# Kernel optimization log

Measured on AMD Instinct MI355X. Metric: run time of the kernel, lower is better.

Reference implementation:

```python
import math
import jax, jax.numpy as jnp
from jax import lax

D_MODEL = 1024
BATCH = 16
SEQ = 2048
DEPTH = 2

GRID_W = 64
CTX_LEN = 256
CONV_DIM = 512
CONV_W = 3
SSM_DIM = 512
SSM_GROUP = 16
SSM_GROUPS = SSM_DIM // SSM_GROUP
SSM_STATE = 64
DT_MIN = 1e-3
DT_MAX = 1e-1
N_HEADS = 8
N_KV_HEADS = 2
HEAD_DIM = 128
GQA_GROUP = N_HEADS // N_KV_HEADS
ATTN_DIM = N_HEADS * HEAD_DIM
KV_DIM = N_KV_HEADS * HEAD_DIM
Q_BLOCK = 128
ROPE_THETA = 10000.0
ATTN_SCALE = HEAD_DIM ** -0.5
N_BRANCH = 3
D_FF = 2816
LN_EPS = 1e-6
RMS_EPS = 1e-6
DEEPNORM_ALPHA = (2 * DEPTH) ** 0.25
DEEPNORM_BETA = (8 * DEPTH) ** -0.25
COL_SIZES = (KV_DIM, KV_DIM, SSM_DIM, ATTN_DIM, CONV_DIM, CONV_DIM, CONV_DIM, N_BRANCH * D_MODEL)
N_CTX_KEEP = 3
IN_COLS = sum(COL_SIZES)


def _layernorm(t):
    tf = t.astype(jnp.float32)
    mu = jnp.mean(tf, -1, keepdims=True)
    var = jnp.mean(jnp.square(tf - mu), -1, keepdims=True)
    return ((tf - mu) * lax.rsqrt(var + LN_EPS)).astype(t.dtype)


def _rmsnorm(t, g):
    tf = t.astype(jnp.float32)
    return (tf * lax.rsqrt(jnp.mean(tf * tf, -1, keepdims=True) + RMS_EPS)).astype(t.dtype) * g


def _modulate(t, shift, scale):
    return _layernorm(t) * (1.0 + scale) + shift


def _split_cols(z, n_groups):
    parts, off = [], 0
    for size in COL_SIZES[:n_groups]:
        parts.append(z[..., off:off + size])
        off += size
    return parts


def _dwconv(t, w):
    pad = CONV_W // 2
    n = t.shape[1]
    tp = jnp.pad(t, ((0, 0), (pad, pad), (0, 0)))
    out = tp[:, 0:n] * w[0]
    for k in range(1, CONV_W):
        out = out + tp[:, k:k + n] * w[k]
    return out


def _heads(t, n):
    return t.reshape(t.shape[:-1] + (n, HEAD_DIM))


def _axial_rope(rows):
    half = HEAD_DIM // 2
    inv_freq = 1.0 / (ROPE_THETA ** (jnp.arange(0, half, 2, dtype=jnp.float32) / half))
    row = jnp.repeat(jnp.arange(rows, dtype=jnp.float32), GRID_W)
    col = jnp.tile(jnp.arange(GRID_W, dtype=jnp.float32), rows)
    ang = jnp.concatenate([row[:, None] * inv_freq, col[:, None] * inv_freq], -1)
    return jnp.cos(ang), jnp.sin(ang)


def _apply_rope(t, cos, sin):
    tf = t.astype(jnp.float32).reshape(t.shape[:-1] + (HEAD_DIM // 2, 2))
    te, to = tf[..., 0], tf[..., 1]
    cs, sn = cos[:, None, :], sin[:, None, :]
    out = jnp.stack([te * cs - to * sn, te * sn + to * cs], -1)
    return out.reshape(t.shape).astype(t.dtype)


def _attend(q, k, v):
    b, tq = q.shape[:2]
    qg = q.reshape(b, tq, N_KV_HEADS, GQA_GROUP, HEAD_DIM)
    s = jnp.einsum('bqkgd,bskd->bkgqs', qg, k).astype(jnp.float32) * ATTN_SCALE
    p = jax.nn.softmax(s, axis=-1).astype(v.dtype)
    o = jnp.einsum('bkgqs,bskd->bqkgd', p, v)
    return o.reshape(b, tq, ATTN_DIM)


def _block_attention(q, k, v):
    b, n = q.shape[:2]
    qb = q.reshape(b, n // Q_BLOCK, Q_BLOCK, N_HEADS, HEAD_DIM).swapaxes(0, 1)
    o = lax.map(lambda blk: _attend(blk, k, v), qb)
    return o.swapaxes(0, 1).reshape(b, n, ATTN_DIM)


def _zoh(lam_re, lam_im, log_dt, b_re, b_im):
    lam = lax.complex(lam_re.astype(jnp.float32), lam_im.astype(jnp.float32))
    dt = jnp.exp(log_dt.astype(jnp.float32))[:, None]
    lam_bar = jnp.exp(lam * dt)
    bmat = lax.complex(b_re.astype(jnp.float32), b_im.astype(jnp.float32))
    b_bar = ((lam_bar - 1.0) / lam)[..., None] * bmat
    return lam_bar, b_bar


def _ssm_drive(u, b_bar):
    b, n = u.shape[:2]
    ug = u.astype(jnp.float32).reshape(b, n, SSM_GROUPS, SSM_GROUP).astype(jnp.complex64)
    return jnp.einsum('btgh,gph->tbgp', ug, b_bar)


def _diag_scan(lam_bar, bu, reverse):
    a = jnp.broadcast_to(lam_bar, (bu.shape[0], 1) + lam_bar.shape)

    def combine(left, right):
        a_l, b_l = left
        a_r, b_r = right
        return a_r * a_l, a_r * b_l + b_r

    _, s = lax.associative_scan(combine, (a, bu), reverse=reverse, axis=0)
    return s


def _ssm_readout(s, c_mat):
    n, b = s.shape[:2]
    return jnp.real(jnp.einsum('tbgp,ghp->btgh', s, c_mat)).reshape(b, n, SSM_DIM)


def _s5_mixer(u_lat, u_ctx, lam_re, lam_im, log_dt, b_re, b_im, c_re, c_im, ssm_d, need_ctx_out):
    y_lat = ssm_d * u_lat.astype(jnp.float32)
    y_ctx = ssm_d * u_ctx.astype(jnp.float32) if need_ctx_out else None
    for d, reverse in enumerate((False, True)):
        lam_bar, b_bar = _zoh(lam_re[d], lam_im[d], log_dt[d], b_re[d], b_im[d])
        c_mat = lax.complex(c_re[d].astype(jnp.float32), c_im[d].astype(jnp.float32))
        s_ctx = _diag_scan(lam_bar, _ssm_drive(u_ctx, b_bar), reverse)
        s_end = s_ctx[0] if reverse else s_ctx[-1]
        first = -1 if reverse else 0
        bu_lat = _ssm_drive(u_lat, b_bar).at[first].add(lam_bar * s_end)
        s_lat = _diag_scan(lam_bar, bu_lat, reverse)
        y_lat = y_lat + _ssm_readout(s_lat, c_mat)
        if need_ctx_out:
            y_ctx = y_ctx + _ssm_readout(s_ctx, c_mat)
    return y_lat.astype(u_lat.dtype), (y_ctx.astype(u_ctx.dtype) if need_ctx_out else None)


def _glu(y, w_glu):
    a, g = jnp.split(jax.nn.gelu(y) @ w_glu, 2, axis=-1)
    return a * jax.nn.sigmoid(g)


def _merge(gate_logits, y_conv, y_ssm, y_attn):
    g_conv, g_ssm, g_attn = jnp.split(jax.nn.sigmoid(gate_logits), N_BRANCH, axis=-1)
    return g_conv * y_conv + g_ssm * y_ssm + g_attn * y_attn


def _token_mixer(h_lat, h_ctx, cos, sin, w_in, conv_w, w_conv_out,
                 lam_re, lam_im, log_dt, b_re, b_im, c_re, c_im, ssm_d, w_glu,
                 q_norm_g, k_norm_g, w_attn_out, w_o, need_ctx_out):
    n_ctx_groups = len(COL_SIZES) if need_ctx_out else N_CTX_KEEP
    z_lat = h_lat @ w_in
    z_ctx = h_ctx @ w_in[:, :sum(COL_SIZES[:n_ctx_groups])]
    k_l, v_l, u_l, q_l, ax_l, bg_l, cg_l, gt_l = _split_cols(z_lat, len(COL_SIZES))
    ctx_parts = _split_cols(z_ctx, n_ctx_groups)
    k_c, v_c, u_c = ctx_parts[:N_CTX_KEEP]

    k_c = _rmsnorm(_heads(k_c, N_KV_HEADS), k_norm_g)
    v_c = _heads(v_c, N_KV_HEADS)
    k_l = _apply_rope(_rmsnorm(_heads(k_l, N_KV_HEADS), k_norm_g), cos, sin)
    q_l = _apply_rope(_rmsnorm(_heads(q_l, N_HEADS), q_norm_g), cos, sin)
    k_all = jnp.concatenate([k_c, k_l], axis=1)
    v_all = jnp.concatenate([v_c, _heads(v_l, N_KV_HEADS)], axis=1)
    attn_lat = _block_attention(q_l, k_all, v_all) @ w_attn_out

    s5_lat, s5_ctx = _s5_mixer(u_l, u_c, lam_re, lam_im, log_dt, b_re, b_im, c_re, c_im, ssm_d, need_ctx_out)
    ssm_lat = _glu(s5_lat, w_glu)

    conv_lat = (bg_l * _dwconv(cg_l * ax_l, conv_w)) @ w_conv_out

    out_lat = _merge(gt_l, conv_lat, ssm_lat, attn_lat) @ w_o
    if not need_ctx_out:
        return out_lat, None

    q_c, ax_c, bg_c, cg_c, gt_c = ctx_parts[N_CTX_KEEP:]
    q_c = _rmsnorm(_heads(q_c, N_HEADS), q_norm_g)
    attn_ctx = _attend(q_c, k_c, v_c) @ w_attn_out
    ssm_ctx = _glu(s5_ctx, w_glu)
    conv_ctx = (bg_c * _dwconv(cg_c * ax_c, conv_w)) @ w_conv_out
    out_ctx = _merge(gt_c, conv_ctx, ssm_ctx, attn_ctx) @ w_o
    return out_lat, out_ctx


def _conv_ffn(h, w_up, conv_w, conv_b, w_down):
    u, v = jnp.split(h @ w_up, 2, axis=-1)
    return (jax.nn.gelu(_dwconv(u, conv_w) + conv_b) * v) @ w_down


def _post_norm(res, update, g, b):
    return _layernorm(DEEPNORM_ALPHA * res + update) * g + b


def setup_inputs(seed: int = 0) -> dict:
    key = jax.random.key(seed)
    keys = iter(jax.random.split(key, 40))

    def nrm(shape, std):
        return std * jax.random.normal(next(keys), shape, dtype=jnp.float32)

    L, D = DEPTH, D_MODEL
    G, P, H = SSM_GROUPS, SSM_STATE, SSM_GROUP
    lam_re = -0.5 + nrm((L, 2, G, P), 0.01)
    lam_im = jnp.pi * jnp.arange(P, dtype=jnp.float32) + nrm((L, 2, G, P), 0.01)
    log_dt = jax.random.uniform(next(keys), (L, 2, G), jnp.float32, math.log(DT_MIN), math.log(DT_MAX))
    return {
        'x': nrm((BATCH, SEQ, D), 1.0),
        'c': nrm((BATCH, D), 1.0),
        'ctx': nrm((BATCH, CTX_LEN, D), 1.0),
        'c_ctx': nrm((D,), 1.0),
        'w_mod': nrm((L, D, 6 * D), 0.5 * D ** -0.5),
        'b_mod': nrm((L, 6 * D), 0.02),
        'w_in': nrm((L, D, IN_COLS), D ** -0.5),
        'conv_w': nrm((L, CONV_W, CONV_DIM), CONV_W ** -0.5),
        'w_conv_out': nrm((L, CONV_DIM, D), CONV_DIM ** -0.5),
        'ssm_lam_re': lam_re,
        'ssm_lam_im': lam_im,
        'ssm_log_dt': log_dt,
        'ssm_b_re': nrm((L, 2, G, P, H), (2 * H) ** -0.5),
        'ssm_b_im': nrm((L, 2, G, P, H), (2 * H) ** -0.5),
        'ssm_c_re': nrm((L, 2, G, H, P), 0.5),
        'ssm_c_im': nrm((L, 2, G, H, P), 0.5),
        'ssm_d': nrm((L, SSM_DIM), 1.0),
        'w_glu': nrm((L, SSM_DIM, 2 * D), SSM_DIM ** -0.5),
        'q_norm_g': 1.0 + nrm((L, HEAD_DIM), 0.02),
        'k_norm_g': 1.0 + nrm((L, HEAD_DIM), 0.02),
        'w_attn_out': nrm((L, ATTN_DIM, D), ATTN_DIM ** -0.5),
        'w_o': nrm((L, D, D), DEEPNORM_BETA * D ** -0.5),
        'ln1_g': 1.0 + nrm((L, D), 0.02),
        'ln1_b': nrm((L, D), 0.02),
        'ffn_w_up': nrm((L, D, 2 * D_FF), D ** -0.5),
        'ffn_conv_w': nrm((L, CONV_W, D_FF), CONV_W ** -0.5),
        'ffn_conv_b': nrm((L, D_FF), 0.02),
        'ffn_w_down': nrm((L, D_FF, D), DEEPNORM_BETA * D_FF ** -0.5),
        'ln2_g': 1.0 + nrm((L, D), 0.02),
        'ln2_b': nrm((L, D), 0.02),
    }


def reference(x, c, ctx, c_ctx, w_mod, b_mod, w_in, conv_w, w_conv_out,
              ssm_lam_re, ssm_lam_im, ssm_log_dt, ssm_b_re, ssm_b_im, ssm_c_re, ssm_c_im, ssm_d, w_glu,
              q_norm_g, k_norm_g, w_attn_out, w_o, ln1_g, ln1_b,
              ffn_w_up, ffn_conv_w, ffn_conv_b, ffn_w_down, ln2_g, ln2_b):
    rows = x.shape[1] // GRID_W
    cos, sin = _axial_rope(rows)
    sc = jax.nn.silu(c)
    sc_ctx = jax.nn.silu(c_ctx)
    for i in range(DEPTH):
        last = i == DEPTH - 1
        mod_lat = (sc @ w_mod[i] + b_mod[i])[:, None, :]
        mod_ctx = sc_ctx @ w_mod[i] + b_mod[i]
        sh1, sc1, g1, sh2, sc2, g2 = jnp.split(mod_lat, 6, axis=-1)
        csh1, csc1, cg1, csh2, csc2, cg2 = jnp.split(mod_ctx, 6, axis=-1)

        m_lat, m_ctx = _token_mixer(
            _modulate(x, sh1, sc1), _modulate(ctx, csh1, csc1), cos, sin,
            w_in[i], conv_w[i], w_conv_out[i],
            ssm_lam_re[i], ssm_lam_im[i], ssm_log_dt[i], ssm_b_re[i], ssm_b_im[i],
            ssm_c_re[i], ssm_c_im[i], ssm_d[i], w_glu[i],
            q_norm_g[i], k_norm_g[i], w_attn_out[i], w_o[i], not last)
        x = _post_norm(x, g1 * m_lat, ln1_g[i], ln1_b[i])
        f_lat = _conv_ffn(_modulate(x, sh2, sc2), ffn_w_up[i], ffn_conv_w[i], ffn_conv_b[i], ffn_w_down[i])
# ... rest of the reference not shown
```

## Files before the change

### kernel.hip

```cpp
#include <hip/hip_runtime.h>
#include <hip/hip_cooperative_groups.h>
#include <cstdio>
#include <cstdint>
namespace cg = cooperative_groups;

#ifndef PROBE_MASK
#define PROBE_MASK 0
#endif
#ifndef MK_MULTI
#define MK_MULTI 0
#endif

#define LAS __attribute__((address_space(3)))
typedef unsigned short bf16_t;
typedef short bf16x8 __attribute__((ext_vector_type(8)));
typedef short s16x4 __attribute__((ext_vector_type(4)));
typedef float f32x4 __attribute__((ext_vector_type(4)));
typedef float f32x2 __attribute__((ext_vector_type(2)));
typedef float f32x16 __attribute__((ext_vector_type(16)));
typedef unsigned u32x4 __attribute__((ext_vector_type(4)));
typedef unsigned u32x2 __attribute__((ext_vector_type(2)));

constexpr int D = 1024, NBATCH = 16, SEQ = 2048, CTX = 256, DEPTH = 2;
constexpr int HBT = 8;
constexpr int ML = HBT * SEQ, MC = HBT * CTX, MH = ML + MC;
constexpr int INC = 6656, DFF = 2816, SEQA = SEQ + CTX;
constexpr int NCH = SEQA / 16, A2R = 2048;
constexpr float LN_EPS = 1e-6f, RMS_EPS = 1e-6f;
constexpr float DN_ALPHA = 1.4142135623730951f;

constexpr size_t MiB = 1u << 20;
constexpr size_t WS_MODV = 1 * MiB;
constexpr size_t WS_ROPE = 2 * MiB;
constexpr size_t WS_LP = 3 * MiB;
constexpr size_t WS_KT = 5 * MiB;
constexpr size_t WS_EB = 8 * MiB;
constexpr size_t WS_TR = 16 * MiB;
constexpr size_t WS_CTXRES = 32 * MiB;
constexpr size_t WS_WB = 48 * MiB;
constexpr size_t WS_H = 86 * MiB;
constexpr size_t WS_BIG = 158 * MiB;
constexpr size_t WS_KB = WS_BIG, WS_VB = WS_KB + 9 * MiB, WS_QO = WS_VB + 9 * MiB, WS_AX = WS_QO + 36 * MiB, WS_BG = WS_AX + 18 * MiB,
                 WS_CG = WS_BG + 18 * MiB, WS_GT = WS_CG + 18 * MiB, WS_A2 = WS_GT + 108 * MiB, WS_MIX_END = WS_A2 + 64 * MiB;
constexpr size_t WS_E2 = WS_MIX_END;
constexpr size_t WS_O2 = WS_E2 + 36 * MiB;
constexpr size_t WS_MG = WS_E2;

constexpr size_t WS_FACT = WS_H + 72 * MiB  , WS_FSB = WS_FACT + 198 * MiB, WS_FEND = WS_FSB + 10 * MiB;
static_assert(WS_FEND <= 512 * MiB, "ws map");
constexpr size_t WS_UV = WS_BIG, WS_ACT = WS_UV + 198 * MiB, WS_SB = WS_ACT + 99 * MiB, WS_END = WS_SB + 5 * MiB;
static_assert(WS_O2 + 36 * MiB <= 512 * MiB && WS_END <= 512 * MiB, "ws map");
constexpr size_t WO_IN = 0, WO_CO = WO_IN + (size_t)INC * D, WO_GLU = WO_CO + (size_t)D * 512, WO_AO = WO_GLU + (size_t)2048 * 512,
                 WO_O = WO_AO + (size_t)D * D, WO_UP = WO_O + (size_t)D * D, WO_DN = WO_UP + (size_t)2 * DFF * D, WO_END = WO_DN + (size_t)D * DFF;
static_assert(WO_END * 2 <= 38 * MiB, "weights");

constexpr int LDS_BYTES = 131072 + 1024 + 8192;

__device__ __forceinline__ unsigned opq(unsigned v) { asm volatile("" : "+s"(v)); return v; }
#define WSP(off) (ws + ((size_t)opq((unsigned)((off) >> 20)) << 20))
__device__ __forceinline__ unsigned cvt_pk_bf16(float lo, float hi) { unsigned r; asm volatile("v_cvt_pk_bf16_f32 %0, %1, %2" : "=v"(r) : "v"(lo), "v"(hi)); return r; }
__device__ __forceinline__ float bflo(unsigned w) { return __uint_as_float(w << 16); }
__device__ __forceinline__ float bfhi(unsigned w) { return __uint_as_float(w & 0xffff0000u); }
__device__ __forceinline__ float sigm(float x) { return __builtin_amdgcn_rcpf(1.0f + __builtin_amdgcn_exp2f(-1.4426950408889634f * x)); }
__device__ __forceinline__ float gelu_t(float x) { const float e = __builtin_amdgcn_exp2f(x * fmaf(x * x, -0.10294324f, -2.3022082f)); return x * __builtin_amdgcn_rcpf(1.0f + e); }
__device__ __forceinline__ float wave_sum(float v) {
#pragma unroll
    for (int o = 1; o < 64; o <<= 1) v += __shfl_xor(v, o);
    return v;
// ... 230 lines not shown
            if (MODE == 1) {
                const int c = u.pn * 128 + colw; u32x4 gtv[4], mgv[4];
#pragma unroll
                for (int m = 0; m < 4; ++m) { const int r = r0 + m * 16; gtv[m] = *(const u32x4*)(GT + (size_t)r * 3072 + 1024 + c); mgv[m] = *(const u32x4*)(MG + (size_t)r * 1024 + c); }
                asm volatile("s_waitcnt vmcnt(0)" ::: "memory");
#pragma unroll
                for (int m = 0; m < 4; ++m) { const int r = r0 + m * 16; float gt[8], mg[8], o[8]; unpack8(gtv[m], gt); unpack8(mgv[m], mg);
                    const f32x4 a0 = acc[ai][0][m][0], a1 = acc[ai][0][m][1], g0 = acc[ai][1][m][0], g1 = acc[ai][1][m][1];
#pragma unroll
                    for (int j = 0; j < 4; ++j) { o[j] = mg[j] + gt[j] * a0[j] * sigm(g0[j]); o[4 + j] = mg[4 + j] + gt[4 + j] * a1[j] * sigm(g1[j]); }
                    *(u32x4*)(MG + (size_t)r * 1024 + c) = pack8(o); }
            } else {
                u32x4 gtv[4][2], mgv[4][2];
#pragma unroll
                for (int m = 0; m < 4; ++m)
#pragma unroll
                    for (int bj = 0; bj < 2; ++bj) { const int r = r0 + m * 16, c = u.pn * 256 + bj * HALF + colw;
                        gtv[m][bj] = *(const u32x4*)(GT + (size_t)r * 3072 + (MODE == 0 ? 0 : 2048) + c);
                        if (MODE == 2) mgv[m][bj] = *(const u32x4*)(MG + (size_t)r * 1024 + c); }
                asm volatile("s_waitcnt vmcnt(0)" ::: "memory");
#pragma unroll
                for (int m = 0; m < 4; ++m)
#pragma unroll
                    for (int bj = 0; bj < 2; ++bj) { const int r = r0 + m * 16, c = u.pn * 256 + bj * HALF + colw; float gt[8], mg[8], o[8];
                        unpack8(gtv[m][bj], gt); if (MODE == 2) unpack8(mgv[m][bj], mg);
                        const f32x4 a0 = acc[ai][bj][m][0], a1 = acc[ai][bj][m][1];
#pragma unroll
                        for (int j = 0; j < 4; ++j) { o[j] = (MODE == 2 ? mg[j] : 0.f) + gt[j] * a0[j]; o[4 + j] = (MODE == 2 ? mg[4 + j] : 0.f) + gt[4 + j] * a1[j]; }
                        *(u32x4*)(MG + (size_t)r * 1024 + c) = pack8(o); }
            }
        }
    }
};
struct EpiRes {
    static constexpr bool PERM = false;
    const float *resL, *resC; float *outL, *outC; const float* gate;
    int hb, mlr;
    __device__ __forceinline__ void operator()(AccRef acc, const Unit& u, int wr, int wc, int fr, int fq) const {
        const bool lat = u.pm < mlr / BM;
        const float* res = lat ? resL : resC; float* out = lat ? outL : outC;
        const int col0 = u.pn * BM + wc * 32 + 4 * fq;
        const int bidx = lat ? hb + ((u.pm * BM) >> 11) : 16;
        const float* gp = gate + (size_t)bidx * 6144 + col0; f32x4 gv[2][2];
#pragma unroll
        for (int bj = 0; bj < 2; ++bj)
#pragma unroll
            for (int n = 0; n < 2; ++n) gv[bj][n] = *(const f32x4*)(gp + bj * HALF + n * 16);
#pragma unroll
        for (int ai = 0; ai < 2; ++ai) {
            const int r0 = u.pm * BM + ai * HALF + wr * 64 + fr; f32x4 rv[4][2][2];
#pragma unroll
            for (int m = 0; m < 4; ++m) { const int r = r0 + m * 16; const size_t off = (size_t)(lat ? r : r - mlr) * 1024 + col0;
#pragma unroll
                for (int bj = 0; bj < 2; ++bj)
#pragma unroll
                    for (int n = 0; n < 2; ++n) rv[m][bj][n] = *(const f32x4*)(res + off + bj * HALF + n * 16); }
            asm volatile("s_waitcnt vmcnt(0)" ::: "memory");
#pragma unroll
            for (int m = 0; m < 4; ++m) { const int r = r0 + m * 16; const size_t off = (size_t)(lat ? r : r - mlr) * 1024 + col0;
#pragma unroll
                for (int bj = 0; bj < 2; ++bj)
#pragma unroll
                    for (int n = 0; n < 2; ++n) *(f32x4*)(out + off + bj * HALF + n * 16) = rv[m][bj][n] * DN_ALPHA + gv[bj][n] * acc[ai][bj][m][n]; }
        }
    }
};
__device__ __forceinline__ float dpp_ror1(float x) { return __int_as_float(__builtin_amdgcn_mov_dpp(__float_as_int(x), 0x121, 0xf, 0xf, false)); }
__device__ __forceinline__ float dpp_rol1(float x) { return __int_as_float(__builtin_amdgcn_mov_dpp(__float_as_int(x), 0x12F, 0xf, 0xf, false)); }
struct EpiUp {
    static constexpr bool PERM = true;
    bf16_t* ACTp; float* SB; const float* fw; const float* fb; LAS float* xl;
    __device__ __forceinline__ void operator()(AccRef acc, const Unit& u, int wr, int wc, int fr, int fq) const {
        const int blk_col = wc * 32 + 8 * fq;
#pragma unroll
        for (int ai = 0; ai < 2; ++ai) { const int blk = ai * 2 + wr;
            if (fr == 0) {
#pragma unroll
                for (int n = 0; n < 2; ++n)
#pragma unroll
                    for (int j = 0; j < 4; ++j) xl[blk * 128 + blk_col + 4 * n + j] = acc[ai][0][0][n][j]; }
            if (fr == 15) {
#pragma unroll
                for (int n = 0; n < 2; ++n)
#pragma unroll
                    for (int j = 0; j < 4; ++j) xl[512 + blk * 128 + blk_col + 4 * n + j] = acc[ai][0][3][n][j]; } }
        asm volatile("s_waitcnt lgkmcnt(0)" ::: "memory"); __builtin_amdgcn_s_barrier(); asm volatile("" ::: "memory");
        const int acol0 = u.pn * 128 + blk_col;
        float w0[8], w1[8], w2[8], bb[8];
#pragma unroll
        for (int q = 0; q < 8; ++q) { w0[q] = fw[acol0 + q]; w1[q] = fw[DFF + acol0 + q]; w2[q] = fw[2 * DFF + acol0 + q]; bb[q] = fb[acol0 + q]; }
#pragma unroll
        for (int ai = 0; ai < 2; ++ai) { const int blk = ai * 2 + wr;
#pragma unroll
            for (int m = 0; m < 4; ++m) {
                const int rt = ai * HALF + wr * 64 + m * 16 + fr;
                float o[8];
#pragma unroll
// ... 152 lines not shown
    for (int d0 = 0; d0 < 4; ++d0) Ow[orow * (unsigned)LDO + (unsigned)(d0 * 32 + r32e)] = (bf16_t)(cvt_pk_bf16(o[d0][r] * rli[r], 0.f) & 0xffffu); }
  __syncthreads();
#undef LD8
#undef SLOAD
#undef SWRITE
#undef SWAIT
#undef RESC
}
}

struct Args { const float* in[30]; float* out; unsigned char* ws; int ph_lo, ph_hi; };

__device__ __forceinline__ void transpose_item(const float* W, int K, int N, bf16_t* WT, int k0, int n0, int dst_row0, LAS float* scr, int lane) {
    float wv[32];
#pragma unroll
    for (int i = 0; i < 32; ++i) { const int kk = 2 * i + (lane >> 5); wv[i] = W[(size_t)(k0 + kk) * N + n0 + (lane & 31)]; }
#pragma unroll
    for (int i = 0; i < 32; ++i) { const int kk = 2 * i + (lane >> 5); scr[kk * 33 + (lane & 31)] = wv[i]; }
    asm volatile("s_waitcnt lgkmcnt(0)" ::: "memory");
    const int c = lane & 7;
#pragma unroll
    for (int j = 0; j < 4; ++j) { const int n = (lane >> 3) + 8 * j; const LAS float* s = scr + (8 * c) * 33 + n;
        u32x4 o; o.x = cvt_pk_bf16(s[0 * 33], s[1 * 33]); o.y = cvt_pk_bf16(s[2 * 33], s[3 * 33]); o.z = cvt_pk_bf16(s[4 * 33], s[5 * 33]); o.w = cvt_pk_bf16(s[6 * 33], s[7 * 33]);
        *(u32x4*)(WT + (size_t)(dst_row0 + n) * K + k0 + 8 * c) = o; }
    asm volatile("s_waitcnt lgkmcnt(0)" ::: "memory");
}
__device__ __forceinline__ int up_row(int n0) { return n0 < DFF ? (n0 >> 7) * 256 + (n0 & 127) : ((n0 - DFF) >> 7) * 256 + 128 + ((n0 - DFF) & 127); }
__device__ __forceinline__ int glu_row(int n0) { return n0 < 1024 ? (n0 >> 7) * 256 + (n0 & 127) : ((n0 - 1024) >> 7) * 256 + 128 + ((n0 - 1024) & 127); }

__device__ __forceinline__ void ld_row(f32x4 (&v)[4], const float* src, int lane) {
#pragma unroll
    for (int q = 0; q < 4; ++q) v[q] = *(const f32x4*)(src + lane * 4 + 256 * q);
}
__device__ __forceinline__ void ln_stats(f32x4 (&v)[4], float& rstd) {
    float s = 0.f;
#pragma unroll
    for (int q = 0; q < 4; ++q) s += (v[q][0] + v[q][1]) + (v[q][2] + v[q][3]);
    const float mean = wave_sum(s) * (1.f / D); float s2 = 0.f;
#pragma unroll
    for (int q = 0; q < 4; ++q) { v[q] = v[q] - mean; s2 += (v[q][0] * v[q][0] + v[q][1] * v[q][1]) + (v[q][2] * v[q][2] + v[q][3] * v[q][3]); }
    rstd = rsqrtf(wave_sum(s2) * (1.f / D) + LN_EPS);
}
__device__ __forceinline__ void ln_mod_regs(f32x4 (&v)[4], const float* shift, const float* scale, bf16_t* dst, int lane, bool ok) {
    float rstd; ln_stats(v, rstd);
    if (ok) {
#pragma unroll
        for (int q = 0; q < 4; ++q) { const int c = lane * 4 + 256 * q; const f32x4 sc = *(const f32x4*)(scale + c), sh = *(const f32x4*)(shift + c);
            const f32x4 y = v[q] * rstd * (sc + 1.0f) + sh; u32x2 w; w.x = cvt_pk_bf16(y[0], y[1]); w.y = cvt_pk_bf16(y[2], y[3]); *(u32x2*)(dst + c) = w; }
    }
}
__device__ __forceinline__ void post_norm_regs(f32x4 (&v)[4], float* rx, const float* lg, const float* lb, bool do_mod, const float* shift, const float* scale, bf16_t* dst, int lane, bool ok) {
    float rstd; ln_stats(v, rstd);
#pragma unroll
    for (int q = 0; q < 4; ++q) { const int c = lane * 4 + 256 * q; v[q] = v[q] * rstd * *(const f32x4*)(lg + c) + *(const f32x4*)(lb + c); if (ok) *(f32x4*)(rx + c) = v[q]; }
    if (do_mod) ln_mod_regs(v, shift, scale, dst, lane, ok);
}

#define XB_TMO      128
#define XB_XCNT(j)  (256  + 64 * (j))
#define XB_XSUB(j)  (1280 + 64 * (j))
#define XB_XGEN(j)  (2304 + 64 * (j))
#define XB_TOP      3328
#define XB_TOPGEN   3392
#define XCD_BAR_WORDS 3456
#define XB_SPIN_CAP (1u << 18)

__device__ __forceinline__ unsigned xb_ld(unsigned* p)              { return __hip_atomic_load(p, __ATOMIC_RELAXED, __HIP_MEMORY_SCOPE_AGENT); }
__device__ __forceinline__ unsigned xb_add(unsigned* p, unsigned v) { return __hip_atomic_fetch_add(p, v, __ATOMIC_RELAXED, __HIP_MEMORY_SCOPE_AGENT); }
__device__ __forceinline__ unsigned xb_xcc_id() { return (unsigned)__builtin_amdgcn_s_getreg((3 << 11) | 20) & 0xFu; }
#define XB_SPIN(cond, bar) do { unsigned _sp = 0; while (cond) { __builtin_amdgcn_s_sleep(1); \
    if ((++_sp & 255u) == 0u) { if (xb_ld(&(bar)[XB_TMO])) break; if (_sp > XB_SPIN_CAP) { atomicAdd(&(bar)[XB_TMO], 1u); break; } } } } while (0)

struct XcdBarrier {
    unsigned* bar; unsigned x;
    volatile LAS unsigned* st;
};

__device__ __forceinline__ XcdBarrier xcd_barrier_post(unsigned* bar, volatile LAS unsigned* st) {
    XcdBarrier b; b.bar = bar; b.x = xb_xcc_id(); b.st = st;
    if (threadIdx.x == 0) (void)xb_add(&bar[XB_XCNT(b.x)], 1u);
    return b;
}
__device__ __forceinline__ void xcd_barrier_complete(unsigned* bar, unsigned x, unsigned& nloc, unsigned& nx) {
    const unsigned G = gridDim.x * gridDim.y * gridDim.z;
    unsigned sum, cnt, mine, sp = 0u;
    for (;;) {
        sum = 0u; cnt = 0u; mine = 0u;
// ... 16 lines not shown
        if (nloc == 0u) { xcd_barrier_complete(bar, b.x, nloc, nx); b.st[0] = nloc; b.st[1] = nx; }
        const unsigned old = xb_add(&bar[XB_XSUB(b.x)], 1u);
        const unsigned gen = old / nloc;
        if (old + 1u == (gen + 1u) * nloc) {
            __builtin_amdgcn_fence(__ATOMIC_RELEASE, "agent");
            asm volatile("s_waitcnt vmcnt(0)" ::: "memory");
            const unsigned og = xb_add(&bar[XB_TOP], 1u);
            const unsigned tg = og / nx;
            if (og + 1u == (tg + 1u) * nx) xb_add(&bar[XB_TOPGEN], 1u);
            else XB_SPIN(xb_ld(&bar[XB_TOPGEN]) == tg, bar);
            __builtin_amdgcn_fence(__ATOMIC_ACQUIRE, "agent");
            xb_add(&bar[XB_XGEN(b.x)], 1u);
            asm volatile("s_waitcnt vmcnt(0)" ::: "memory");
        } else {
            XB_SPIN(xb_ld(&bar[XB_XGEN(b.x)]) == gen, bar);
            __builtin_amdgcn_fence(__ATOMIC_ACQUIRE, "agent");
            asm volatile("s_waitcnt vmcnt(0)" ::: "memory");
        }
    }
    __syncthreads();
}


    typedef const __attribute__((address_space(4))) unsigned char* kptr_t;
#define PH_LOCALS \
    unsigned lz_ = 0u; asm volatile("" : "+v"(lz_)); const int lane = (int)__builtin_amdgcn_mbcnt_hi(~0u, __builtin_amdgcn_mbcnt_lo(~0u, lz_)); \
    int G = G0; asm volatile("" : "+s"(G)); int bx = bx0; asm volatile("" : "+s"(bx)); int wave = wave0; asm volatile("" : "+s"(wave)); \
    const int NGW = G * 8; const long NGT = (long)G * 512; (void)NGW; (void)NGT; const int tid = wave * 64 + lane; \
    const int gw = bx * 8 + wave; const long gt = (long)bx * 512 + tid; (void)gw; (void)gt; (void)lane; \
    __attribute__((address_space(1))) unsigned char* ws_ = (__attribute__((address_space(1))) unsigned char*)a.ws; asm volatile("" : "+s"(ws_)); unsigned char* const ws = (unsigned char*)ws_; \
    kptr_t kp = (kptr_t)__builtin_amdgcn_kernarg_segment_ptr(); asm volatile("" : "+s"(kp)); (void)kp;
#define INP(k) ((const float*)(*(const __attribute__((address_space(1))) float* const __attribute__((address_space(4)))*)(kp + 8 * (k))))
#define MODV ((float*)WSP(WS_MODV))
#define ROPEC ((float*)WSP(WS_ROPE))
#define ROPES (ROPEC + 2048 * 64)
#define LP ((f32x2*)WSP(WS_LP))
#define KT ((float*)WSP(WS_KT))
#define EBm ((bf16_t*)WSP(WS_EB))
#define TRm ((bf16_t*)WSP(WS_TR))
#define CTXRES ((float*)WSP(WS_CTXRES))
#define WB ((bf16_t*)WSP(WS_WB))
#define Hb ((bf16_t*)WSP(WS_H + (size_t)hf * 36 * MiB))
#define HbF ((bf16_t*)WSP(WS_H))
#define KB ((bf16_t*)WSP(WS_KB))
#define VB ((bf16_t*)WSP(WS_VB))
#define QO ((bf16_t*)WSP(WS_QO))
#define AX ((bf16_t*)WSP(WS_AX))
#define BGb ((bf16_t*)WSP(WS_BG))
#define CGb ((bf16_t*)WSP(WS_CG))
#define GT ((bf16_t*)WSP(WS_GT))
#define A2 ((bf16_t*)WSP(WS_A2))
#define E2 ((bf16_t*)WSP(WS_E2))
#define MG ((bf16_t*)WSP(WS_MG))
#define O2 ((bf16_t*)WSP(WS_O2))
#define CV ((bf16_t*)WSP(WS_H + (size_t)hf * 36 * MiB))
#define Yb ((bf16_t*)WSP(WS_H + (size_t)hf * 36 * MiB + 18 * MiB))
#define UV ((bf16_t*)WSP(WS_UV))
#define ACT ((bf16_t*)WSP(WS_ACT))
#define SBF ((float*)WSP(WS_FSB))
#define ACTF ((bf16_t*)WSP(WS_FACT))
#define x_in INP(0)
#define c_in INP(1)
#define ctx_in INP(2)
#define cctx_in INP(3)
#define modL (MODV + (size_t)layer * 17 * 6144)
#define EBl (EBm + (size_t)layer * 32 * 256 * 256)
// ... 17 lines not shown
                        if (r < I_IN) { W = INP(6) + (size_t)layer * D * INC; K = D; N = INC; WT = (bf16_t*)(WSP(WS_WB + WO_IN * 2)); }
                        else if ((r -= I_IN) < I_CO) { W = INP(8) + (size_t)layer * 512 * D; K = 512; N = D; WT = (bf16_t*)(WSP(WS_WB + WO_CO * 2)); }
                        else if ((r -= I_CO) < I_GLU) { W = INP(17) + (size_t)layer * 512 * 2048; K = 512; N = 2048; WT = (bf16_t*)(WSP(WS_WB + WO_GLU * 2)); glu = true; }
                        else if ((r -= I_GLU) < I_AO) { W = INP(20) + (size_t)layer * D * D; K = D; N = D; WT = (bf16_t*)(WSP(WS_WB + WO_AO * 2)); }
                        else if ((r -= I_AO) < I_O) { W = INP(21) + (size_t)layer * D * D; K = D; N = D; WT = (bf16_t*)(WSP(WS_WB + WO_O * 2)); }
                        else if ((r -= I_O) < I_UP) { W = INP(24) + (size_t)layer * D * 2 * DFF; K = D; N = 2 * DFF; WT = (bf16_t*)(WSP(WS_WB + WO_UP * 2)); upw = true; }
                        else { r -= I_UP; W = INP(27) + (size_t)layer * DFF * D; K = DFF; N = D; WT = (bf16_t*)(WSP(WS_WB + WO_DN * 2)); }
                        const int nblk = N / 32, kb = r / nblk, nb = r % nblk, n0 = 32 * nb;
                        transpose_item(W, K, N, WT, 64 * kb, n0, glu ? glu_row(n0) : (upw ? up_row(n0) : n0), scr, lane);
                    }
                    } { PH_LOCALS
                    for (long i = gt; i < 32L * 256 * 32; i += NGT) {
                        const int k8 = (int)(i & 31), n = (int)((i >> 5) & 255), g = (int)(i >> 13);
                        const int tau = n >> 4, h = n & 15, tp = k8 >> 1, h0 = (k8 & 1) * 8; float o[8];
                        const float* kf = KT + ((((size_t)layer * 2 + 0) * 32 + g) * 16) * 256; const float* kr = KT + ((((size_t)layer * 2 + 1) * 32 + g) * 16) * 256;
#pragma unroll
                        for (int j = 0; j < 8; ++j) { const int hp = h0 + j; float v = 0.f;
                            if (tp <= tau) v += kf[(tau - tp) * 256 + h * 16 + hp];
                            if (tp >= tau) v += kr[(tp - tau) * 256 + h * 16 + hp];
                            if (tp == tau && hp == h) v += INP(16)[layer * 512 + g * 16 + h];
                            o[j] = v; }
                        *(u32x4*)(TRm + (((size_t)layer * 32 + g) * 256 + n) * 512 + k8 * 8) = pack8(o);
                    } }
}
__device__ __forceinline__ int hrow_of(int m) {
    if (m < NBATCH * SEQ) { const int b = m >> 11, t = m & 2047; return (b >> 3) * MH + (b & 7) * SEQ + t; }
    const int mc = m - NBATCH * SEQ, b = mc >> 8, t = mc & 255; return (b >> 3) * MH + ML + (b & 7) * CTX + t;
}
template <int layer, int hf>
__device__ __forceinline__ void g_phase(const Args& a, LAS unsigned char* lds, const int G0, const int bx0, const int wave0) {
    constexpr bool last = (layer == DEPTH - 1);
    { PH_LOCALS
        pg8::Gemm g{MG, (bf16_t*)(WSP(WS_WB + WO_O * 2))}; pg8::Order S; S.init((last ? ML : MH) / 256, 4, G, hf == 0 ? G - 1 - bx : bx);
        pg8::EpiRes E{resL0, resC0, outL, outC, modL + 2048, hf * HBT, ML}; pg8::gemm_phase<D, D, D>(lds, g, S, E, tid);
    }
}
template <int layer, int hf>
__device__ __forceinline__ void layer_half(const Args& a, LAS unsigned char* lds, unsigned char* lds_raw, int& ph, const XcdBarrier& xbar, const int G0, const int bx0, const int wave0) {
    constexpr bool last = (layer == DEPTH - 1);
            RUNP(3) {
                if (hf == 1) g_phase<layer, 0>(a, lds, G0, bx0, wave0);
                PH_LOCALS
                pg8::Gemm g{Hb, (bf16_t*)(WSP(WS_WB + WO_IN * 2))}; pg8::Order S;
                if (!last) S.init(MH / 256, INC / 256, G, bx); else { S.init(ML / 256, INC / 256, G, bx); S.xM0 = ML / 256; S.xNN = 4; S.xcnt = (MC / 256) * 4; }
                pg8::EpiIn E{ws, INP(18) + layer * 128, INP(19) + layer * 128, (LAS float*)(lds + 131072 + 1024)};
                pg8::gemm_phase<D, D, D>(lds, g, S, E, tid);
            }
            SEAM();
            RUNP(4) {
                for (int L = bx0; L < 256; L += G0) {
                    const int g = L >> 3, bl = L & 7;
                    { PH_LOCALS pg8::Gemm g1{A2, EBl}; pg8::OneUnit S{L, g}; pg8::EpiSsm1 E{E2}; pg8::gemm_phase<512, 256, 256>(lds, g1, S, E, tid); }
                    asm volatile("s_waitcnt vmcnt(0)" ::: "memory");
                    { PH_LOCALS
                    if (wave < 2) { const int d = wave, p = lane;
                        unsigned* base = (unsigned*)(A2 + ((size_t)(g * A2R + bl * 256) * 512 + 256 + d * 128 + p * 2));
                        const unsigned* ebase = (const unsigned*)(E2 + ((size_t)(g * A2R + bl * 256) * 256 + d * 128 + p * 2));
                        const f32x2 l16 = LP[((((size_t)layer * 2 + d) * 32 + g) * 64 + p) * 18 + 16];
                        float sr = 0.f, si = 0.f;
#pragma unroll 1
                        for (int i0 = 0; i0 < NCH; i0 += 48) {
                            unsigned e[48];
#pragma unroll
                            for (int j = 0; j < 48; ++j) { const int i = i0 + j; const int c = d == 0 ? i : (i < 16 ? 15 - i : 159 - i); e[j] = ebase[(size_t)c * 128]; }
#pragma unroll
                            for (int j = 0; j < 48; ++j) { const int i = i0 + j; const int c = d == 0 ? i : (i < 16 ? 15 - i : 159 - i);
                                base[(size_t)c * 256] = cvt_pk_bf16(sr, si);
// ... 30 lines not shown
                        if (ok[j]) *(u32x4*)(CV + offs[j]) = pack8(o); }
                } }
            }
            RUNP(5) {
                { PH_LOCALS
                const int v = (G % 8 == 0) ? (bx % 8) * (G / 8) + bx / 8 : bx;
                const int nun = 512 + (last ? 0 : 64);
                for (int un = v; un < nun; un += G) {
                    if (un < 512) { const int pr = un >> 5, w = un & 31, bl = pr >> 1, kvh = pr & 1, h = kvh * 4 + (w >> 3), qb = w & 7;
                        bf16_t* Qb = QO + (size_t)(bl * 2048 + qb * 256) * 1024 + h * 128;
                        att::attn_dense_body(Qb, KB + (size_t)bl * SEQA * 256 + kvh * 128, VB + (size_t)bl * SEQA * 256 + kvh * 128, O2 + (Qb - QO), SEQA, (char*)lds_raw, tid, wave);
                    } else { const int w = un - 512, bl = w >> 3, h = w & 7, kvh = h >> 2;
                        bf16_t* Qb = QO + (size_t)(ML + bl * 256) * 1024 + h * 128;
                        att::attn_dense_body(Qb, KB + (size_t)bl * SEQA * 256 + kvh * 128, VB + (size_t)bl * SEQA * 256 + kvh * 128, O2 + (Qb - QO), CTX, (char*)lds_raw, tid, wave);
                    }
                } }
            }
            SEAM();
            RUNP(7) {
                const int nMm = (last ? ML : MH) / 256;
                { PH_LOCALS pg8::Gemm g{CV, (bf16_t*)(WSP(WS_WB + WO_CO * 2))}; pg8::Order S; S.init(nMm, 4, G, bx); pg8::EpiMerge<0> E{ws}; pg8::gemm_phase<512, 512, 512>(lds, g, S, E, tid); }
                asm volatile("s_waitcnt vmcnt(0)" ::: "memory"); asm volatile("s_waitcnt vmcnt(0)" ::: "memory"); __syncthreads();
                { PH_LOCALS pg8::Gemm g{Yb, (bf16_t*)(WSP(WS_WB + WO_GLU * 2))}; pg8::Order S; S.init(nMm, 4, G, bx); S.sub = 2; pg8::EpiMerge<1> E{ws}; pg8::gemm_phase<512, 512, 512>(lds, g, S, E, tid); }
                asm volatile("s_waitcnt vmcnt(0)" ::: "memory"); asm volatile("s_waitcnt vmcnt(0)" ::: "memory"); __syncthreads();
                { PH_LOCALS pg8::Gemm g{O2, (bf16_t*)(WSP(WS_WB + WO_AO * 2))}; pg8::Order S; S.init(nMm, 4, G, bx); pg8::EpiMerge<2> E{ws}; pg8::gemm_phase<D, D, D>(lds, g, S, E, tid); }
            }
            SEAM();
            if (hf == 1) {
            RUNP(8) { g_phase<layer, 1>(a, lds, G0, bx0, wave0); }
            SEAM();
            }
}

constexpr int FML = NBATCH * SEQ, FMC = NBATCH * CTX, FMH = FML + FMC;
template <int layer>
__device__ __forceinline__ void ffn_full(const Args& a, LAS unsigned char* lds, unsigned char* lds_raw, int& ph, const XcdBarrier& xbar, const int G0, const int bx0, const int wave0) {
    constexpr bool last = (layer == DEPTH - 1);
            RUNP(9) { PH_LOCALS
                const float* lg = INP(22) + layer * D; const float* lb = INP(23) + layer * D;
                constexpr int NR = last ? FML : FMH;
                for (int mb = gw; mb < NR; mb += 4 * NGW) {
                    f32x4 v[4][4]; int mm[4]; bool ok[4];
#pragma unroll
                    for (int j = 0; j < 4; ++j) { const int m = mb + j * NGW; ok[j] = m < NR; mm[j] = ok[j] ? m : mb;
                        ld_row(v[j], mm[j] < FML ? a.out + (size_t)mm[j] * D : CTXRES + (size_t)(mm[j] - FML) * D, lane); }
#pragma unroll
                    for (int j = 0; j < 4; ++j) { const bool lat = mm[j] < FML; float* rx = lat ? a.out + (size_t)mm[j] * D : CTXRES + (size_t)(mm[j] - FML) * D;
                        const float* mv = modL + (size_t)(lat ? (mm[j] >> 11) : 16) * 6144;
                        post_norm_regs(v[j], rx, lg, lb, true, mv + 3072, mv + 4096, HbF + (size_t)mm[j] * D, lane, ok[j]); }
                }
            }
            SEAM();
            RUNP(10) { PH_LOCALS pg8::Gemm g{HbF, (bf16_t*)(WSP(WS_WB + WO_UP * 2))}; pg8::Order S; S.init((last ? FML : FMH) / 256, 2 * DFF / 256, G, bx);
                pg8::EpiUp E{ACTF, SBF, INP(25) + (size_t)layer * 3 * DFF, INP(26) + (size_t)layer * DFF, (LAS float*)(lds + 131072 + 1024)}; pg8::gemm_phase<D, D, D>(lds, g, S, E, tid); }
            SEAM();
            RUNP(12) {
                { PH_LOCALS
                pg8::Order S; S.init((last ? FML : FMH) / 256, 4, G, bx); pg8::Unit u;
                const float* fw = INP(25) + (size_t)layer * 3 * DFF; const float* fb = INP(26) + (size_t)layer * DFF;
                for (int i = 0; S.next(i, u); ++i) {
                    const int pm = u.pm; const bool lat = pm < FML / 256; const bool seq_first = lat ? (pm & 7) == 0 : true, seq_last = lat ? (pm & 7) == 7 : true;
                    const float* sb = SBF + (size_t)pm * 6 * DFF;
#pragma unroll
                    for (int it_ = 0; it_ < (2 * DFF) / 512; ++it_) { const int idx = tid + it_ * 512; const int which = idx >= DFF ? 1 : 0, c = idx - which * DFF;
                        float pv, uc, nx, vv;
                        if (which == 0) { pv = seq_first ? 0.f : sb[-3 * DFF + c]; uc = sb[c]; nx = sb[DFF + c]; vv = sb[4 * DFF + c]; }
                        else { pv = sb[2 * DFF + c]; uc = sb[3 * DFF + c]; nx = seq_last ? 0.f : sb[6 * DFF + c]; vv = sb[5 * DFF + c]; }
                        const float o = gelu_t(fw[c] * pv + fw[DFF + c] * uc + fw[2 * DFF + c] * nx + fb[c]) * vv;
                        ACTF[(size_t)(pm * 256 + (which ? 255 : 0)) * DFF + c] = (bf16_t)(cvt_pk_bf16(o, 0.f) & 0xffffu); }
                }
                asm volatile("s_waitcnt vmcnt(0)" ::: "memory"); __syncthreads(); }
                { PH_LOCALS
                pg8::Gemm g{ACTF, (bf16_t*)(WSP(WS_WB + WO_DN * 2))}; pg8::Order S; S.init((last ? FML : FMH) / 256, 4, G, bx);
                pg8::EpiRes E{a.out, CTXRES, a.out, CTXRES, modL + 5120, 0, FML}; pg8::gemm_phase<DFF, DFF, DFF>(lds, g, S, E, tid); }
            }
            SEAM();
            RUNP(13) {
                if (!last) convert_weights<layer + 1>(a, lds, G0, bx0, wave0);
                { PH_LOCALS
                const float* lg = INP(28) + layer * D; const float* lb = INP(29) + layer * D;
                const float* modN = MODV + (size_t)(last ? layer : layer + 1) * 17 * 6144;
                constexpr int NR = last ? FML : FMH;
                for (int mb = gw; mb < NR; mb += 4 * NGW) {
                    f32x4 v[4][4]; int mm[4]; bool ok[4];
#pragma unroll
                    for (int j = 0; j < 4; ++j) { const int m = mb + j * NGW; ok[j] = m < NR; mm[j] = ok[j] ? m : mb;
                        ld_row(v[j], mm[j] < FML ? a.out + (size_t)mm[j] * D : CTXRES + (size_t)(mm[j] - FML) * D, lane); }
#pragma unroll
                    for (int j = 0; j < 4; ++j) { const bool lat = mm[j] < FML; float* rx = lat ? a.out + (size_t)mm[j] * D : CTXRES + (size_t)(mm[j] - FML) * D;
                        const float* mv = modN + (size_t)(lat ? (mm[j] >> 11) : 16) * 6144;
                        post_norm_regs(v[j], rx, lg, lb, !last, mv, mv + 1024, HbF + (size_t)hrow_of(mm[j]) * D, lane, ok[j]); }
                } }
            }
            SEAM();
}

__global__ void __launch_bounds__(512) mega_fwd(Args a) {
    extern __shared__ __attribute__((aligned(16))) unsigned char lds_raw[];
    LAS unsigned char* lds = (LAS unsigned char*)lds_raw;
    cg::grid_group grid = cg::this_grid();
    const int G0 = gridDim.x, bx0 = blockIdx.x, wave0 = __builtin_amdgcn_readfirstlane(threadIdx.x >> 6);
    int ph = 0;
    if (blockIdx.x == 0) for (int i = threadIdx.x; i < XCD_BAR_WORDS; i += 512) __hip_atomic_store((unsigned*)a.ws + i, 0u, __ATOMIC_RELAXED, __HIP_MEMORY_SCOPE_AGENT);
    if (threadIdx.x < 64) ((volatile LAS unsigned*)(lds + 131072))[threadIdx.x] = 0u;
    __syncthreads();

    RUNP(0) {
        { PH_LOCALS
        LAS float* sl = (LAS float*)lds;
        LAS float* red = (LAS float*)(lds + 17 * 1024 * 4);
        if (bx < 2 * 96) {
            for (int i = tid; i < 17 * 1024; i += 512) { const int j = i >> 10, k = i & 1023; const float v = j < 16 ? c_in[j * 1024 + k] : cctx_in[k]; sl[i] = v * sigm(v); }
            __syncthreads();
            for (int it = bx; it < 2 * 96; it += G) {
                const int layer = it / 96, n = (it % 96) * 64 + lane;
                const float* W = INP(4) + (size_t)layer * D * 6144;
                float acc[17];
#pragma unroll
                for (int j = 0; j < 17; ++j) acc[j] = 0.f;
                for (int k = wave * 128; k < wave * 128 + 128; ++k) { const float w = W[(size_t)k * 6144 + n];
#pragma unroll
                    for (int j = 0; j < 17; ++j) acc[j] += sl[j * 1024 + k] * w; }
#pragma unroll
                for (int j = 0; j < 17; ++j) red[(wave * 17 + j) * 64 + lane] = acc[j];
// ... 118 lines not shown
```

Baseline: 4.730 ms.

## Defer post-norm writeback into next GEMM residual epilogue via saved row stats

The post-norm phases no longer write the normalized residual stream back to memory (except on the last layer). They store only each row's mean and rstd. The following residual GEMM epilogue (FFN down-projection, and the next layer's output projection) applies that normalization on the fly when it reads the residual. This saves a full fp32 write of the activation stream per post-norm. In exchange the epilogue does extra loads and arithmetic and is split into smaller halves to limit register pressure.

```diff
diff --git a/kernel.hip b/kernel.hip
--- a/kernel.hip
+++ b/kernel.hip
@@ -26,6 +26,7 @@
 constexpr int ML = HBT * SEQ, MC = HBT * CTX, MH = ML + MC;
 constexpr int INC = 6656, DFF = 2816, SEQA = SEQ + CTX;
 constexpr int NCH = SEQA / 16, A2R = 2048;
+constexpr int FML = NBATCH * SEQ, FMC = NBATCH * CTX, FMH = FML + FMC;
 constexpr float LN_EPS = 1e-6f, RMS_EPS = 1e-6f;
 constexpr float DN_ALPHA = 1.4142135623730951f;
 
@@ -34,6 +35,7 @@
 constexpr size_t WS_ROPE = 2 * MiB;
 constexpr size_t WS_LP = 3 * MiB;
 constexpr size_t WS_KT = 5 * MiB;
+constexpr size_t WS_STATS = 7 * MiB;
 constexpr size_t WS_EB = 8 * MiB;
 constexpr size_t WS_TR = 16 * MiB;
 constexpr size_t WS_CTXRES = 32 * MiB;
@@ -330,37 +332,44 @@
         }
     }
 };
-struct EpiRes {
+template <bool LN> struct EpiRes {
     static constexpr bool PERM = false;
     const float *resL, *resC; float *outL, *outC; const float* gate;
     int hb, mlr;
+    const float *stats, *lg, *lb; int sL, sC;
     __device__ __forceinline__ void operator()(AccRef acc, const Unit& u, int wr, int wc, int fr, int fq) const {
         const bool lat = u.pm < mlr / BM;
         const float* res = lat ? resL : resC; float* out = lat ? outL : outC;
         const int col0 = u.pn * BM + wc * 32 + 4 * fq;
         const int bidx = lat ? hb + ((u.pm * BM) >> 11) : 16;
-        const float* gp = gate + (size_t)bidx * 6144 + col0; f32x4 gv[2][2];
+        const float* gp = gate + (size_t)bidx * 6144 + col0; f32x4 gv[2][2], lgv[2][2], lbv[2][2];
 #pragma unroll
         for (int bj = 0; bj < 2; ++bj)
 #pragma unroll
-            for (int n = 0; n < 2; ++n) gv[bj][n] = *(const f32x4*)(gp + bj * HALF + n * 16);
-#pragma unroll
-        for (int ai = 0; ai < 2; ++ai) {
-            const int r0 = u.pm * BM + ai * HALF + wr * 64 + fr; f32x4 rv[4][2][2];
-#pragma unroll
-            for (int m = 0; m < 4; ++m) { const int r = r0 + m * 16; const size_t off = (size_t)(lat ? r : r - mlr) * 1024 + col0;
-#pragma unroll
-                for (int bj = 0; bj < 2; ++bj)
-#pragma unroll
-                    for (int n = 0; n < 2; ++n) rv[m][bj][n] = *(const f32x4*)(res + off + bj * HALF + n * 16); }
-            asm volatile("s_waitcnt vmcnt(0)" ::: "memory");
-#pragma unroll
-            for (int m = 0; m < 4; ++m) { const int r = r0 + m * 16; const size_t off = (size_t)(lat ? r : r - mlr) * 1024 + col0;
-#pragma unroll
-                for (int bj = 0; bj < 2; ++bj)
-#pragma unroll
-                    for (int n = 0; n < 2; ++n) *(f32x4*)(out + off + bj * HALF + n * 16) = rv[m][bj][n] * DN_ALPHA + gv[bj][n] * acc[ai][bj][m][n]; }
-        }
+            for (int n = 0; n < 2; ++n) { gv[bj][n] = *(const f32x4*)(gp + bj * HALF + n * 16);
+                if (LN) { lgv[bj][n] = *(const f32x4*)(lg + col0 + bj * HALF + n * 16); lbv[bj][n] = *(const f32x4*)(lb + col0 + bj * HALF + n * 16); } }
+#pragma unroll
+        for (int ai = 0; ai < 2; ++ai)
+#pragma unroll
+            for (int mh = 0; mh < 2; ++mh) {
+                const int r0 = u.pm * BM + ai * HALF + wr * 64 + mh * 32 + fr; f32x4 rv[2][2][2]; f32x2 st[2];
+#pragma unroll
+                for (int m = 0; m < 2; ++m) { const int r = r0 + m * 16; const int rr = lat ? r : r - mlr; const size_t off = (size_t)rr * 1024 + col0;
+                    if (LN) st[m] = *(const f32x2*)(stats + 2 * (size_t)(lat ? sL + r : sC + rr));
+#pragma unroll
+                    for (int bj = 0; bj < 2; ++bj)
+#pragma unroll
+                        for (int n = 0; n < 2; ++n) rv[m][bj][n] = *(const f32x4*)(res + off + bj * HALF + n * 16); }
+                asm volatile("s_waitcnt vmcnt(0)" ::: "memory");
+#pragma unroll
+                for (int m = 0; m < 2; ++m) { const int r = r0 + m * 16; const size_t off = (size_t)(lat ? r : r - mlr) * 1024 + col0;
+#pragma unroll
+                    for (int bj = 0; bj < 2; ++bj)
+#pragma unroll
+                        for (int n = 0; n < 2; ++n) { f32x4 x = rv[m][bj][n];
+                            if (LN) x = (x - st[m].x) * st[m].y * lgv[bj][n] + lbv[bj][n];
+                            *(f32x4*)(out + off + bj * HALF + n * 16) = x * DN_ALPHA + gv[bj][n] * acc[ai][bj][mh * 2 + m][n]; } }
+            }
     }
 };
 __device__ __forceinline__ float dpp_ror1(float x) { return __int_as_float(__builtin_amdgcn_mov_dpp(__float_as_int(x), 0x121, 0xf, 0xf, false)); }
@@ -579,27 +588,28 @@
 #pragma unroll
     for (int q = 0; q < 4; ++q) v[q] = *(const f32x4*)(src + lane * 4 + 256 * q);
 }
-__device__ __forceinline__ void ln_stats(f32x4 (&v)[4], float& rstd) {
+__device__ __forceinline__ void ln_stats(f32x4 (&v)[4], float& rstd, float& mean_out) {
     float s = 0.f;
 #pragma unroll
     for (int q = 0; q < 4; ++q) s += (v[q][0] + v[q][1]) + (v[q][2] + v[q][3]);
-    const float mean = wave_sum(s) * (1.f / D); float s2 = 0.f;
+    const float mean = wave_sum(s) * (1.f / D); mean_out = mean; float s2 = 0.f;
 #pragma unroll
     for (int q = 0; q < 4; ++q) { v[q] = v[q] - mean; s2 += (v[q][0] * v[q][0] + v[q][1] * v[q][1]) + (v[q][2] * v[q][2] + v[q][3] * v[q][3]); }
     rstd = rsqrtf(wave_sum(s2) * (1.f / D) + LN_EPS);
 }
 __device__ __forceinline__ void ln_mod_regs(f32x4 (&v)[4], const float* shift, const float* scale, bf16_t* dst, int lane, bool ok) {
-    float rstd; ln_stats(v, rstd);
+    float rstd, mean_; ln_stats(v, rstd, mean_);
     if (ok) {
 #pragma unroll
         for (int q = 0; q < 4; ++q) { const int c = lane * 4 + 256 * q; const f32x4 sc = *(const f32x4*)(scale + c), sh = *(const f32x4*)(shift + c);
             const f32x4 y = v[q] * rstd * (sc + 1.0f) + sh; u32x2 w; w.x = cvt_pk_bf16(y[0], y[1]); w.y = cvt_pk_bf16(y[2], y[3]); *(u32x2*)(dst + c) = w; }
     }
 }
-__device__ __forceinline__ void post_norm_regs(f32x4 (&v)[4], float* rx, const float* lg, const float* lb, bool do_mod, const float* shift, const float* scale, bf16_t* dst, int lane, bool ok) {
-    float rstd; ln_stats(v, rstd);
-#pragma unroll
-    for (int q = 0; q < 4; ++q) { const int c = lane * 4 + 256 * q; v[q] = v[q] * rstd * *(const f32x4*)(lg + c) + *(const f32x4*)(lb + c); if (ok) *(f32x4*)(rx + c) = v[q]; }
+__device__ __forceinline__ void post_norm_regs(f32x4 (&v)[4], float* rx, const float* lg, const float* lb, bool do_mod, const float* shift, const float* scale, bf16_t* dst, int lane, bool ok, bool write_x, float* st2) {
+    float rstd, mean_; ln_stats(v, rstd, mean_);
+    if (!write_x && ok && lane == 0) *(f32x2*)st2 = (f32x2){mean_, rstd};
+#pragma unroll
+    for (int q = 0; q < 4; ++q) { const int c = lane * 4 + 256 * q; v[q] = v[q] * rstd * *(const f32x4*)(lg + c) + *(const f32x4*)(lb + c); if (ok && write_x) *(f32x4*)(rx + c) = v[q]; }
     if (do_mod) ln_mod_regs(v, shift, scale, dst, lane, ok);
 }
 
@@ -682,6 +692,7 @@
     kptr_t kp = (kptr_t)__builtin_amdgcn_kernarg_segment_ptr(); asm volatile("" : "+s"(kp)); (void)kp;
 #define INP(k) ((const float*)(*(const __attribute__((address_space(1))) float* const __attribute__((address_space(4)))*)(kp + 8 * (k))))
 #define MODV ((float*)WSP(WS_MODV))
+#define STATS ((float*)WSP(WS_STATS))
 #define ROPEC ((float*)WSP(WS_ROPE))
 #define ROPES (ROPEC + 2048 * 64)
 #define LP ((f32x2*)WSP(WS_LP))
@@ -765,7 +776,8 @@
     constexpr bool last = (layer == DEPTH - 1);
     { PH_LOCALS
         pg8::Gemm g{MG, (bf16_t*)(WSP(WS_WB + WO_O * 2))}; pg8::Order S; S.init((last ? ML : MH) / 256, 4, G, hf == 0 ? G - 1 - bx : bx);
-        pg8::EpiRes E{resL0, resC0, outL, outC, modL + 2048, hf * HBT, ML}; pg8::gemm_phase<D, D, D>(lds, g, S, E, tid);
+        pg8::EpiRes<(layer > 0)> E{resL0, resC0, outL, outC, modL + 2048, hf * HBT, ML, STATS, INP(28) + (layer > 0 ? layer - 1 : 0) * D, INP(29) + (layer > 0 ? layer - 1 : 0) * D, hf * ML, FML + hf * MC};
+        pg8::gemm_phase<D, D, D>(lds, g, S, E, tid);
     }
 }
 template <int layer, int hf>
@@ -862,7 +874,6 @@
             }
 }
 
-constexpr int FML = NBATCH * SEQ, FMC = NBATCH * CTX, FMH = FML + FMC;
 template <int layer>
 __device__ __forceinline__ void ffn_full(const Args& a, LAS unsigned char* lds, unsigned char* lds_raw, int& ph, const XcdBarrier& xbar, const int G0, const int bx0, const int wave0) {
     constexpr bool last = (layer == DEPTH - 1);
@@ -877,7 +888,7 @@
 #pragma unroll
                     for (int j = 0; j < 4; ++j) { const bool lat = mm[j] < FML; float* rx = lat ? a.out + (size_t)mm[j] * D : CTXRES + (size_t)(mm[j] - FML) * D;
                         const float* mv = modL + (size_t)(lat ? (mm[j] >> 11) : 16) * 6144;
-                        post_norm_regs(v[j], rx, lg, lb, true, mv + 3072, mv + 4096, HbF + (size_t)mm[j] * D, lane, ok[j]); }
+                        post_norm_regs(v[j], rx, lg, lb, true, mv + 3072, mv + 4096, HbF + (size_t)mm[j] * D, lane, ok[j], false, STATS + 2 * (size_t)mm[j]); }
                 }
             }
             SEAM();
@@ -902,7 +913,7 @@
                 asm volatile("s_waitcnt vmcnt(0)" ::: "memory"); __syncthreads(); }
                 { PH_LOCALS
                 pg8::Gemm g{ACTF, (bf16_t*)(WSP(WS_WB + WO_DN * 2))}; pg8::Order S; S.init((last ? FML : FMH) / 256, 4, G, bx);
-                pg8::EpiRes E{a.out, CTXRES, a.out, CTXRES, modL + 5120, 0, FML}; pg8::gemm_phase<DFF, DFF, DFF>(lds, g, S, E, tid); }
+                pg8::EpiRes<true> E{a.out, CTXRES, a.out, CTXRES, modL + 5120, 0, FML, STATS, INP(22) + layer * D, INP(23) + layer * D, 0, FML}; pg8::gemm_phase<DFF, DFF, DFF>(lds, g, S, E, tid); }
             }
             SEAM();
             RUNP(13) {
@@ -919,7 +930,7 @@
 #pragma unroll
                     for (int j = 0; j < 4; ++j) { const bool lat = mm[j] < FML; float* rx = lat ? a.out + (size_t)mm[j] * D : CTXRES + (size_t)(mm[j] - FML) * D;
                         const float* mv = modN + (size_t)(lat ? (mm[j] >> 11) : 16) * 6144;
-                        post_norm_regs(v[j], rx, lg, lb, !last, mv, mv + 1024, HbF + (size_t)hrow_of(mm[j]) * D, lane, ok[j]); }
+                        post_norm_regs(v[j], rx, lg, lb, !last, mv, mv + 1024, HbF + (size_t)hrow_of(mm[j]) * D, lane, ok[j], last, STATS + 2 * (size_t)mm[j]); }
                 } }
             }
             SEAM();
```

Result: no change. 4.656 ms (-1.6%).
